# Performance work log

Measured on AMD Instinct MI355X. Metric: run time of the kernel, lower is better.

The kernel has to match this reference:

```python
"""One layer of a bidirectional hybrid encoder trunk.

Layer (sandwich RMSNorm around every sub-layer, macaron half-step FFNs):
  x = x + 1/2 * post1(SwiGLU_1(pre1(x)))
  u = pre_mix(x)
  [c_q | c_kv | k_rope_raw | x_pool | gate_logits] = u @ W_in   (one combined input projection)
  y_attn = MLA(c_q, c_kv, k_rope_raw) @ W_o_attn                 (latent attention, decoupled rotary key)
  y_pool = MultiScalePool(x_pool) @ W_o_pool                      (windows 2/4/8/16, centred, minus token)
  g_attn, g_pool = sigmoid(gate_logits)                           (per-channel gates from the input)
  x = x + post_mix(((g_attn * y_attn) + (g_pool * y_pool)) @ W_out)
  x = x + 1/2 * post2(SwiGLU_2(pre2(x)))
  x = final_norm(x)

Inputs: x (BATCH, SEQ, D_MODEL) float32, positions (BATCH, SEQ) int32, per-layer weights with a
leading DEPTH axis. Output: (BATCH, SEQ, D_MODEL).
"""
import math
import jax, jax.numpy as jnp
from jax import lax

D_MODEL = 1024
BATCH = 8
SEQ = 2048
DEPTH = 1

N_HEADS = 8
QK_NOPE_DIM = 128
QK_ROPE_DIM = 64
V_HEAD_DIM = 128
Q_LORA_RANK = 384
KV_LORA_RANK = 256
ROPE_THETA = 10000.0
Q_BLOCK = 128
POOL_WINDOWS = (2, 4, 8, 16)
POOL_GROUP = 128
POOL_WIDTH = POOL_GROUP * len(POOL_WINDOWS)
D_FF = 2816
MACARON_WEIGHT = 0.5
N_BRANCHES = 2
NORM_EPS = 1e-6
IN_OFFSETS = [
    Q_LORA_RANK,
    Q_LORA_RANK + KV_LORA_RANK,
    Q_LORA_RANK + KV_LORA_RANK + QK_ROPE_DIM,
    Q_LORA_RANK + KV_LORA_RANK + QK_ROPE_DIM + POOL_WIDTH,
]
IN_WIDTH = Q_LORA_RANK + KV_LORA_RANK + QK_ROPE_DIM + POOL_WIDTH + N_BRANCHES * D_MODEL


def _rmsnorm(x, g):
    xf = x.astype(jnp.float32)
    y = xf * lax.rsqrt(jnp.mean(xf * xf, axis=-1, keepdims=True) + NORM_EPS)
    return (y * g.astype(jnp.float32)).astype(x.dtype)


def _swiglu(x, w_gate, w_up, w_down):
    return (jax.nn.silu(x @ w_gate) * (x @ w_up)) @ w_down


def _rope(x, cos, sin):
    half = x.shape[-1] // 2
    x1, x2 = x[..., :half], x[..., half:]
    return jnp.concatenate([x1 * cos - x2 * sin, x2 * cos + x1 * sin], axis=-1)


def _mla(c_q, c_kv, k_r, positions, q_a_norm_g, w_uq, kv_a_norm_g, w_uk, w_uv):
    b, s, _ = c_q.shape
    q = (_rmsnorm(c_q, q_a_norm_g) @ w_uq).reshape(b, s, N_HEADS, QK_NOPE_DIM + QK_ROPE_DIM)
    q_nope, q_rope = q[..., :QK_NOPE_DIM], q[..., QK_NOPE_DIM:]
    c_kv = _rmsnorm(c_kv, kv_a_norm_g)
    k_nope = (c_kv @ w_uk).reshape(b, s, N_HEADS, QK_NOPE_DIM)
    v = (c_kv @ w_uv).reshape(b, s, N_HEADS, V_HEAD_DIM)
    inv_freq = ROPE_THETA ** (-jnp.arange(0, QK_ROPE_DIM, 2, dtype=jnp.float32) / QK_ROPE_DIM)
    ang = positions.astype(jnp.float32)[..., None] * inv_freq
    cos = jnp.cos(ang).astype(c_q.dtype)
    sin = jnp.sin(ang).astype(c_q.dtype)
    k_rope = _rope(k_r, cos, sin)
    q_rope = _rope(q_rope, cos[:, :, None, :], sin[:, :, None, :])
    scale = 1.0 / math.sqrt(QK_NOPE_DIM + QK_ROPE_DIM)
    nb = s // Q_BLOCK

    def to_blocks(t):
        return t.reshape(b, nb, Q_BLOCK, *t.shape[2:]).swapaxes(0, 1)

    def attend(qs):
        qn, qr = qs
        logits = (jnp.einsum('bqhd,bkhd->bhqk', qn, k_nope)
                  + jnp.einsum('bqhd,bkd->bhqk', qr, k_rope))
        p = jax.nn.softmax(logits.astype(jnp.float32) * scale, axis=-1).astype(v.dtype)
        return jnp.einsum('bhqk,bkhd->bqhd', p, v)

    o = lax.map(attend, (to_blocks(q_nope), to_blocks(q_rope)))
    return o.swapaxes(0, 1).reshape(b, s, N_HEADS * V_HEAD_DIM)


def _centred_mean(xg, window):
    s = xg.shape[1]
    xf = xg.astype(jnp.float32)
    csum = jnp.concatenate([jnp.zeros_like(xf[:, :1]), jnp.cumsum(xf, axis=1)], axis=1)
    left = window // 2
    right = window - 1 - left
    t = jnp.arange(s)
    lo = jnp.clip(t - left, 0, s)
    hi = jnp.clip(t + right + 1, 0, s)
    total = jnp.take(csum, hi, axis=1) - jnp.take(csum, lo, axis=1)
    count = (hi - lo).astype(jnp.float32)
    return (total / count[None, :, None]).astype(xg.dtype)


def _pool_mixer(xp, pool_w, pool_scale):
    groups = []
    for gi, w in enumerate(POOL_WINDOWS):
        xg = xp[..., gi * POOL_GROUP:(gi + 1) * POOL_GROUP]
        groups.append(_centred_mean(xg, w) - xg)
    d = jnp.stack(groups, axis=2)
    y = jnp.einsum('bsgc,gcd->bsgd', d, pool_w)
    return y.reshape(xp.shape[0], xp.shape[1], POOL_WIDTH) * pool_scale


def setup_inputs(seed: int = 0) -> dict:
    key = jax.random.key(seed)
    ks = list(jax.random.split(key, 32))

    def dense(k, shape, fan_in):
        return jax.random.normal(k, shape, jnp.float32) * (fan_in ** -0.5)

    def gain(k, shape):
        return 1.0 + 0.05 * jax.random.normal(k, shape, jnp.float32)

    L = DEPTH
    return {
        "x": jax.random.normal(ks[0], (BATCH, SEQ, D_MODEL), jnp.float32),
        "positions": jnp.broadcast_to(jnp.arange(SEQ, dtype=jnp.int32), (BATCH, SEQ)),
        "ffn1_pre_g": gain(ks[1], (L, D_MODEL)),
        "ffn1_w_gate": dense(ks[2], (L, D_MODEL, D_FF), D_MODEL),
        "ffn1_w_up": dense(ks[3], (L, D_MODEL, D_FF), D_MODEL),
        "ffn1_w_down": dense(ks[4], (L, D_FF, D_MODEL), D_FF),
        "ffn1_post_g": gain(ks[5], (L, D_MODEL)),
        "mix_pre_g": gain(ks[6], (L, D_MODEL)),
        "w_in": dense(ks[7], (L, D_MODEL, IN_WIDTH), D_MODEL),
        "q_a_norm_g": gain(ks[8], (L, Q_LORA_RANK)),
        "w_uq": dense(ks[9], (L, Q_LORA_RANK, N_HEADS * (QK_NOPE_DIM + QK_ROPE_DIM)), Q_LORA_RANK),
        "kv_a_norm_g": gain(ks[10], (L, KV_LORA_RANK)),
        "w_uk": dense(ks[11], (L, KV_LORA_RANK, N_HEADS * QK_NOPE_DIM), KV_LORA_RANK),
        "w_uv": dense(ks[12], (L, KV_LORA_RANK, N_HEADS * V_HEAD_DIM), KV_LORA_RANK),
        "w_o_attn": dense(ks[13], (L, N_HEADS * V_HEAD_DIM, D_MODEL), N_HEADS * V_HEAD_DIM),
        "pool_w": dense(ks[14], (L, len(POOL_WINDOWS), POOL_GROUP, POOL_GROUP), POOL_GROUP),
        "pool_scale": gain(ks[15], (L, POOL_WIDTH)),
        "w_o_pool": dense(ks[16], (L, POOL_WIDTH, D_MODEL), POOL_WIDTH),
        "w_out": dense(ks[17], (L, D_MODEL, D_MODEL), D_MODEL),
        "mix_post_g": gain(ks[18], (L, D_MODEL)),
        "ffn2_pre_g": gain(ks[19], (L, D_MODEL)),
        "ffn2_w_gate": dense(ks[20], (L, D_MODEL, D_FF), D_MODEL),
        "ffn2_w_up": dense(ks[21], (L, D_MODEL, D_FF), D_MODEL),
        "ffn2_w_down": dense(ks[22], (L, D_FF, D_MODEL), D_FF),
        "ffn2_post_g": gain(ks[23], (L, D_MODEL)),
        "final_g": gain(ks[24], (L, D_MODEL)),
    }


def reference(x, positions, ffn1_pre_g, ffn1_w_gate, ffn1_w_up, ffn1_w_down, ffn1_post_g,
              mix_pre_g, w_in, q_a_norm_g, w_uq, kv_a_norm_g, w_uk, w_uv, w_o_attn,
              pool_w, pool_scale, w_o_pool, w_out, mix_post_g,
              ffn2_pre_g, ffn2_w_gate, ffn2_w_up, ffn2_w_down, ffn2_post_g, final_g):
    for l in range(DEPTH):
        f1 = _swiglu(_rmsnorm(x, ffn1_pre_g[l]), ffn1_w_gate[l], ffn1_w_up[l], ffn1_w_down[l])
        x = x + MACARON_WEIGHT * _rmsnorm(f1, ffn1_post_g[l])

        u = _rmsnorm(x, mix_pre_g[l])
        z = u @ w_in[l]
        c_q, c_kv, k_r, x_pool, gate_logits = jnp.split(z, IN_OFFSETS, axis=-1)
        y_attn = _mla(c_q, c_kv, k_r, positions, q_a_norm_g[l], w_uq[l],
                      kv_a_norm_g[l], w_uk[l], w_uv[l]) @ w_o_attn[l]
        y_pool = _pool_mixer(x_pool, pool_w[l], pool_scale[l]) @ w_o_pool[l]
        g_attn, g_pool = jnp.split(jax.nn.sigmoid(gate_logits), N_BRANCHES, axis=-1)
        mixed = (g_attn * y_attn + g_pool * y_pool) @ w_out[l]
        x = x + _rmsnorm(mixed, mix_post_g[l])

        f2 = _swiglu(_rmsnorm(x, ffn2_pre_g[l]), ffn2_w_gate[l], ffn2_w_up[l], ffn2_w_down[l])
        x = x + MACARON_WEIGHT * _rmsnorm(f2, ffn2_post_g[l])

        x = _rmsnorm(x, final_g[l])
    return x
```

## Files before the change

kernel.hip:

```cpp
#include <hip/hip_runtime.h>
#include <hip/hip_cooperative_groups.h>
#include <cstdio>
#include <cmath>
#include <cstdint>
namespace cg = cooperative_groups;

#define LAS __attribute__((address_space(3)))
typedef unsigned short bf16_t;
typedef short bf16x8 __attribute__((ext_vector_type(8)));
typedef short s16x4 __attribute__((ext_vector_type(4)));
typedef float f32x2 __attribute__((ext_vector_type(2)));
typedef float f32x4 __attribute__((ext_vector_type(4)));
typedef float f32x16 __attribute__((ext_vector_type(16)));
typedef unsigned u32x4 __attribute__((ext_vector_type(4)));
typedef unsigned u32x2 __attribute__((ext_vector_type(2)));

constexpr int DM = 1024, NB = 8, SEQ = 2048, M = NB * SEQ, NH = 8, QL = 384, KVL = 256, DFF = 2816, INW = 3264;
constexpr float EPS = 1e-6f;
constexpr int NTHREADS = 512, NWAVES = 8;
constexpr int LDS_STAGE = 131072, LDS_BYTES = LDS_STAGE + 16;

constexpr size_t MiB = 1048576;
constexpr size_t OFF_WGU = 0;
constexpr size_t OFF_WD = OFF_WGU + (size_t)5632 * 1024 * 2;
// ... 236 lines not shown
                for (int bj = 0; bj < 2; ++bj) { f32x4 v0 = acc[ai][bj][m][0], v1 = acc[ai][bj][m][1];
                    const int c = col0 + bj * HALF, w = c % 192;
                    if (w >= 128) { const int i0 = (w - 128) >> 1; const f32x4 cs = *(const f32x4*)(TAB + (size_t)row * 64 + i0), sn = *(const f32x4*)(TAB + (size_t)row * 64 + 32 + i0);
                        f32x4 r0, r1;
                        r0[0] = v0[0] * cs[0] - v0[1] * sn[0]; r0[1] = v0[1] * cs[0] + v0[0] * sn[0];
                        r0[2] = v0[2] * cs[1] - v0[3] * sn[1]; r0[3] = v0[3] * cs[1] + v0[2] * sn[1];
                        r1[0] = v1[0] * cs[2] - v1[1] * sn[2]; r1[1] = v1[1] * cs[2] + v1[0] * sn[2];
                        r1[2] = v1[2] * cs[3] - v1[3] * sn[3]; r1[3] = v1[3] * cs[3] + v1[2] * sn[3];
                        v0 = r0; v1 = r1; }
                    u32x4 wv; wv.x = cvt_pk_bf16(v0[0], v0[1]); wv.y = cvt_pk_bf16(v0[2], v0[3]); wv.z = cvt_pk_bf16(v1[0], v1[1]); wv.w = cvt_pk_bf16(v1[2], v1[3]);
                    *(u32x4*)(rowp + bj * HALF) = wv; } }
    }
};
struct EpiT1 {
    static constexpr bool PERM = true, AFTER_DRAIN = false;
    const bf16_t* G; bf16_t* F;
    __device__ __forceinline__ void operator()(const Acc& acc, const Unit& u, int wr, int wc, int fr, int fq) const {
        const int row0 = u.pm * BM + wr * 64 + fr, col0 = u.pn * BM + wc * 32 + 8 * fq;
#pragma unroll
        for (int ai = 0; ai < 2; ++ai)
#pragma unroll
            for (int m = 0; m < 4; ++m) { const int row = row0 + ai * HALF + m * 16;
#pragma unroll
                for (int bj = 0; bj < 2; ++bj) { const f32x4 v0 = acc[ai][bj][m][0], v1 = acc[ai][bj][m][1]; const int c = col0 + bj * HALF;
                    const u32x4 gw = *(const u32x4*)(G + (size_t)row * 2048 + c);
                    u32x4 wv;
                    wv.x = cvt_pk_bf16(v0[0] * bf_lo(gw.x), v0[1] * bf_hi(gw.x)); wv.y = cvt_pk_bf16(v0[2] * bf_lo(gw.y), v0[3] * bf_hi(gw.y));
                    wv.z = cvt_pk_bf16(v1[0] * bf_lo(gw.z), v1[1] * bf_hi(gw.z)); wv.w = cvt_pk_bf16(v1[2] * bf_lo(gw.w), v1[3] * bf_hi(gw.w));
                    *(u32x4*)(F + (size_t)row * 1024 + c) = wv; } }
    }
};
struct EpiMX {
    static constexpr bool PERM = true, AFTER_DRAIN = false;
    const bf16_t* G; const bf16_t* F; bf16_t* MX;
    __device__ __forceinline__ void operator()(const Acc& acc, const Unit& u, int wr, int wc, int fr, int fq) const {
        const int row0 = u.pm * BM + wr * 64 + fr, col0 = u.pn * BM + wc * 32 + 8 * fq;
#pragma unroll
        for (int ai = 0; ai < 2; ++ai)
#pragma unroll
            for (int m = 0; m < 4; ++m) { const int row = row0 + ai * HALF + m * 16;
#pragma unroll
                for (int bj = 0; bj < 2; ++bj) { const f32x4 v0 = acc[ai][bj][m][0], v1 = acc[ai][bj][m][1]; const int c = col0 + bj * HALF;
                    const u32x4 gw = *(const u32x4*)(G + (size_t)row * 2048 + 1024 + c);
                    const u32x4 tw = *(const u32x4*)(F + (size_t)row * 1024 + c);
                    u32x4 wv;
                    wv.x = cvt_pk_bf16(bf_lo(tw.x) + v0[0] * bf_lo(gw.x), bf_hi(tw.x) + v0[1] * bf_hi(gw.x)); wv.y = cvt_pk_bf16(bf_lo(tw.y) + v0[2] * bf_lo(gw.y), bf_hi(tw.y) + v0[3] * bf_hi(gw.y));
                    wv.z = cvt_pk_bf16(bf_lo(tw.z) + v1[0] * bf_lo(gw.z), bf_hi(tw.z) + v1[1] * bf_hi(gw.z)); wv.w = cvt_pk_bf16(bf_lo(tw.w) + v1[2] * bf_lo(gw.w), bf_hi(tw.w) + v1[3] * bf_hi(gw.w));
                    *(u32x4*)(MX + (size_t)row * 1024 + c) = wv; } }
    }
};

struct PanelSumSq {
    float* xbuf;
    unsigned* cnt;
    __device__ __forceinline__ void run(const Acc& v, const Unit& u, int wr, int wc, int fr, int fq, LAS unsigned char* lds, int wid, int lane) const {
        LAS float* P = (LAS float*)lds; LAS float* S = (LAS float*)(lds + 4096);
#pragma unroll
        for (int ai = 0; ai < 2; ++ai)
#pragma unroll
            for (int m = 0; m < 4; ++m) { float q = 0.f;
#pragma unroll
                for (int bj = 0; bj < 2; ++bj)
#pragma unroll
                    for (int n = 0; n < 2; ++n) { const f32x4 x = v[ai][bj][m][n]; q += (x[0] * x[0] + x[1] * x[1]) + (x[2] * x[2] + x[3] * x[3]); }
                q += __shfl_xor(q, 16); q += __shfl_xor(q, 32);
                if (fq == 0) P[(ai * HALF + wr * 64 + m * 16 + fr) * 4 + wc] = q; }
        asm volatile("s_waitcnt lgkmcnt(0)" ::: "memory"); __builtin_amdgcn_s_barrier(); asm volatile("" ::: "memory");
        const int row = wid * 32 + (lane & 31);
        if (lane < 32) { const float t = (P[row * 4 + 0] + P[row * 4 + 1]) + (P[row * 4 + 2] + P[row * 4 + 3]);
            __hip_atomic_store(xbuf + ((size_t)(u.pm * BM + row) * 4 + u.pn), t, __ATOMIC_RELAXED, __HIP_MEMORY_SCOPE_AGENT); }
        asm volatile("s_waitcnt vmcnt(0)" ::: "memory");
        if (lane == 0) __hip_atomic_fetch_add(cnt + 64 * u.pm, 1u, __ATOMIC_RELAXED, __HIP_MEMORY_SCOPE_AGENT);
        if (wid == 0) { unsigned sp = 0u;
            while ((unsigned)__builtin_amdgcn_readfirstlane(__hip_atomic_load(cnt + 64 * u.pm, __ATOMIC_RELAXED, __HIP_MEMORY_SCOPE_AGENT)) < 32u) { __builtin_amdgcn_s_sleep(1); if (++sp > (1u << 22)) break; }
            __builtin_amdgcn_fence(__ATOMIC_ACQUIRE, "agent"); }
        asm volatile("s_waitcnt vmcnt(0) lgkmcnt(0)" ::: "memory"); __builtin_amdgcn_s_barrier(); asm volatile("" ::: "memory");
        if (lane < 32) { const float* slot = xbuf + (size_t)(u.pm * BM + row) * 4; float tot = 0.f;
#pragma unroll
            for (int t = 0; t < 4; ++t) tot += __hip_atomic_load(slot + t, __ATOMIC_RELAXED, __HIP_MEMORY_SCOPE_AGENT);
            S[row] = __builtin_amdgcn_rsqf(tot * (1.f / 1024.f) + EPS); }
        asm volatile("s_waitcnt lgkmcnt(0)" ::: "memory"); __builtin_amdgcn_s_barrier(); asm volatile("" ::: "memory");
    }
};
template <bool FINAL> struct EpiResNorm {
    static constexpr bool PERM = false, AFTER_DRAIN = true;
    const float* base; float* out; bf16_t* xn; float wt; const float* gpost; const float* gnext; PanelSumSq st1, st2;
    __device__ __forceinline__ void operator()(const Acc&, const Unit&, int, int, int, int) const {}
    __device__ __forceinline__ void fused(Acc& acc, const Unit& u, int wr, int wc, int fr, int fq, LAS unsigned char* lds, int wid, int lane) const {
        const LAS float* S = (const LAS float*)(lds + 4096);
        const int col0 = u.pn * BM + wc * 32 + 4 * fq;
        st1.run(acc, u, wr, wc, fr, fq, lds, wid, lane);
#pragma unroll
        for (int ai = 0; ai < 2; ++ai)
#pragma unroll
            for (int m = 0; m < 4; ++m) { const int r = ai * HALF + wr * 64 + m * 16 + fr; const float sr = S[r] * wt; const size_t off = (size_t)(u.pm * BM + r) * 1024 + col0;
#pragma unroll
                for (int bj = 0; bj < 2; ++bj)
#pragma unroll
                    for (int n = 0; n < 2; ++n) { const f32x4 bs = *(const f32x4*)(base + off + bj * HALF + n * 16); const f32x4 g = *(const f32x4*)(gpost + col0 + bj * HALF + n * 16);
                        acc[ai][bj][m][n] = bs + acc[ai][bj][m][n] * g * sr; }
                asm volatile("" : "+v"(acc[ai][0][m][0]), "+v"(acc[ai][0][m][1]), "+v"(acc[ai][1][m][0]), "+v"(acc[ai][1][m][1]));
                if (m & 1) asm volatile("" ::: "memory"); }
        st2.run(acc, u, wr, wc, fr, fq, lds, wid, lane);
#pragma unroll
        for (int ai = 0; ai < 2; ++ai)
#pragma unroll
            for (int m = 0; m < 4; ++m) { const int r = ai * HALF + wr * 64 + m * 16 + fr; const float sr = S[r]; const size_t off = (size_t)(u.pm * BM + r) * 1024 + col0;
#pragma unroll
                for (int bj = 0; bj < 2; ++bj)
#pragma unroll
                    for (int n = 0; n < 2; ++n) { const f32x4 x1 = acc[ai][bj][m][n]; const f32x4 g = *(const f32x4*)(gnext + col0 + bj * HALF + n * 16); const f32x4 o = x1 * g * sr;
                        if (FINAL) *(f32x4*)(out + off + bj * HALF + n * 16) = o;
                        else { *(f32x4*)(out + off + bj * HALF + n * 16) = x1; u32x2 w; w.x = cvt_pk_bf16(o[0], o[1]); w.y = cvt_pk_bf16(o[2], o[3]); *(u32x2*)(xn + off + bj * HALF + n * 16) = w; } }
                asm volatile("" ::: "memory"); }
    }
};
}

namespace att {
constexpr int NW = 8, QBLK = 32, KVBLK = 64;
constexpr float SCALE = 0.07216878364870322f;
constexpr float THR = 8.f;
constexpr int LDQ = 1536, LDKV = 2048, LDKR = 64, LDO = 1024;
constexpr int SHM_V = 64 * 128 * 2, SHM_K = 64 * 128 * 2, SHM_R = 64 * 64 * 2;
constexpr int NQL = 4;
constexpr int OFF_V = 0, OFF_K = 2 * SHM_V, OFF_RP = OFF_K + 2 * SHM_K, OFF_WS = OFF_RP + 2 * SHM_R, OFF_QL = OFF_WS + NW * 64 * 4, SHM_ATTN = OFF_QL + NW * NQL * 1024;
static_assert(SHM_ATTN <= LDS_STAGE, "lds");
#define KSWZ(row, colB) ((row) * 256 + ((colB) ^ (((row) & 15) << 4)))
#define RSWZ(row, colB) ((row) * 128 + ((colB) ^ ((((row) >> 1) & 7) << 4)))
#define SBAR() __builtin_amdgcn_sched_barrier(0)
__device__ __forceinline__ int crow(int r, int hi) { return (r & 3) + 8 * (r >> 2) + 4 * hi; }
__device__ __forceinline__ bf16x8 ld8(const bf16_t* p) { return *reinterpret_cast<const bf16x8*>(p); }

__device__ __forceinline__ void partialSM(f32x16& p0, f32x16& p1, float& m_reg, float& mn, float& alpha) {
    constexpr float C = SCALE * 1.4426950408889634f;
    float pmax = p0[0];
#pragma unroll
    for (int r = 1; r < 16; ++r) pmax = fmaxf(pmax, p0[r]);
#pragma unroll
    for (int r = 0; r < 16; ++r) pmax = fmaxf(pmax, p1[r]);
    { auto rr = __builtin_amdgcn_permlane32_swap(__float_as_uint(pmax), __float_as_uint(pmax), false, false);
      pmax = fmaxf(__uint_as_float(rr[0]), __uint_as_float(rr[1])); }
    if (__builtin_expect(__all(pmax - m_reg <= THR / SCALE), 1)) { mn = m_reg; alpha = 1.f; }
    else { mn = fmaxf(m_reg, pmax); alpha = __builtin_amdgcn_exp2f((m_reg - mn) * C); m_reg = mn; }
    float mnC = -mn * C;
#pragma unroll
    for (int r = 0; r < 16; ++r) p0[r] = fmaf(p0[r], C, mnC);
#pragma unroll
    for (int r = 0; r < 16; ++r) p1[r] = fmaf(p1[r], C, mnC);
#pragma unroll
    for (int r = 0; r < 16; ++r) p0[r] = __builtin_amdgcn_exp2f(p0[r]);
}
__device__ __forceinline__ void finishSM(f32x16& p0, f32x16& p1, float alpha, float& l_reg, bf16x8& pa0, bf16x8& pa1, bf16x8& pa2, bf16x8& pa3) {
#pragma unroll
    for (int r = 0; r < 16; ++r) p1[r] = __builtin_amdgcn_exp2f(p1[r]);
    float ps = 0;
#pragma unroll
    for (int r = 0; r < 16; ++r) ps += p0[r];
#pragma unroll
    for (int r = 0; r < 16; ++r) ps += p1[r];
    { auto rr = __builtin_amdgcn_permlane32_swap(__float_as_uint(ps), __float_as_uint(ps), false, false);
      ps = __uint_as_float(rr[0]) + __uint_as_float(rr[1]); }
    l_reg = l_reg * alpha + ps;
#define PK4(P, BASE, OUT) do { unsigned a0 = cvt_pk_bf16(P[BASE + 0], P[BASE + 1]), a1 = cvt_pk_bf16(P[BASE + 2], P[BASE + 3]);   \
    unsigned b0 = cvt_pk_bf16(P[BASE + 4], P[BASE + 5]), b1 = cvt_pk_bf16(P[BASE + 6], P[BASE + 7]);                              \
    auto r0 = __builtin_amdgcn_permlane32_swap(a0, b0, false, false); auto r1 = __builtin_amdgcn_permlane32_swap(a1, b1, false, false); \
    u32x4 w = {r0[0], r1[0], r0[1], r1[1]}; OUT = *reinterpret_cast<bf16x8*>(&w); } while (0)
    PK4(p0, 0, pa0); PK4(p0, 8, pa1); PK4(p1, 0, pa2); PK4(p1, 8, pa3);
#undef PK4
}
__device__ __forceinline__ void qkt(f32x16& p0, f32x16& p1, const char* Ks, const char* Rs, const bf16x8* qr, const char* ql, int r32, int hi) {
    p0 = f32x16{}; p1 = f32x16{};
#pragma unroll
    for (int d0 = 0; d0 < 8; ++d0) { int cb = (d0 * 16 + hi * 8) * 2;
        bf16x8 b0 = *reinterpret_cast<const bf16x8*>(Ks + KSWZ(r32, cb));
        bf16x8 b1 = *reinterpret_cast<const bf16x8*>(Ks + KSWZ(32 + r32, cb));
        p0 = __builtin_amdgcn_mfma_f32_32x32x16_bf16(b0, qr[d0], p0, 0, 0, 0);
        p1 = __builtin_amdgcn_mfma_f32_32x32x16_bf16(b1, qr[d0], p1, 0, 0, 0); }
#pragma unroll
    for (int d0 = 0; d0 < 4; ++d0) { int cb = (d0 * 16 + hi * 8) * 2;
        bf16x8 b0 = *reinterpret_cast<const bf16x8*>(Rs + RSWZ(r32, cb));
        bf16x8 b1 = *reinterpret_cast<const bf16x8*>(Rs + RSWZ(32 + r32, cb));
        const bf16x8 qv = *reinterpret_cast<const bf16x8*>(ql + d0 * 1024);
        p0 = __builtin_amdgcn_mfma_f32_32x32x16_bf16(b0, qv, p0, 0, 0, 0);
        p1 = __builtin_amdgcn_mfma_f32_32x32x16_bf16(b1, qv, p1, 0, 0, 0); }
}
__device__ __forceinline__ int v_st(int k, int c) { const int kk = (k & ~0xC) | ((k & 4) << 1) | ((k & 8) >> 1); return ((kk >> 3) * 4 + (c >> 5)) * 512 + ((kk & 7) * 32 + (c & 31)) * 2; }
__device__ __forceinline__ int v_rd_base(int lane) { return ((lane & 3) << 3) | (((lane >> 2) & 3) << 6) | (((lane >> 4) & 1) << 5) | (((lane >> 5) & 1) << 8); }
constexpr int v_rd_off(int d0, int ks, int half) { return d0 * 512 + ks * 4096 + half * 2048; }
template <int OFF> __device__ __forceinline__ s16x4 tr_read(int vb) {
    s16x4 r; asm volatile("ds_read_b64_tr_b16 %0, %1 offset:%2" : "=&v"(r) : "v"(vb), "i"(OFF) : "memory"); return r;
}
template <int D0> __device__ __forceinline__ void pv_one(f32x16& od, int vb, bf16x8 pa0, bf16x8 pa1, bf16x8 pa2, bf16x8 pa3) {
    const s16x4 l0 = tr_read<v_rd_off(D0, 0, 0)>(vb), h0 = tr_read<v_rd_off(D0, 0, 1)>(vb), l1 = tr_read<v_rd_off(D0, 1, 0)>(vb), h1 = tr_read<v_rd_off(D0, 1, 1)>(vb);
    const s16x4 l2 = tr_read<v_rd_off(D0, 2, 0)>(vb), h2 = tr_read<v_rd_off(D0, 2, 1)>(vb), l3 = tr_read<v_rd_off(D0, 3, 0)>(vb), h3 = tr_read<v_rd_off(D0, 3, 1)>(vb);
    asm volatile("s_waitcnt lgkmcnt(0)" ::: "memory"); SBAR();
// ... 139 lines not shown
    const int nblk = Nout / 32, nitems = (K / 64) * nblk;
    for (int it = gw; it < nitems; it += NGW) {
        const int kb = it / nblk, nb = it % nblk, k0 = 64 * kb, n0 = 32 * nb, np = n0 + (lane & 31);
        const float* colp;
        if (MODE == TR_PLAIN) colp = W0 + np;
        else if (MODE == TR_GU) { const int t = np >> 8, w = np & 255; colp = (w < 128 ? W0 : W1) + t * 128 + (w & 127); }
        else if (MODE == TR_WIN) colp = np < 1216 ? W0 + np : (np < 1280 ? nullptr : W0 + (np - 64));
        else if (MODE == TR_UQ) { const int h = np / 192, w = np % 192; colp = W0 + (w < 128 ? np : h * 192 + 128 + ((w - 128) >> 1) + ((w - 128) & 1) * 32); }
        else colp = np < 1024 ? W0 + np : W1 + (np - 1024);
        float tv[32];
#pragma unroll
        for (int i = 0; i < 32; ++i) { const int kk = 2 * i + (lane >> 5); tv[i] = colp ? colp[(size_t)(k0 + kk) * Nsrc] : 0.f; }
#pragma unroll
        for (int i = 0; i < 32; ++i) { const int kk = 2 * i + (lane >> 5); scr[kk * 33 + (lane & 31)] = tv[i]; }
        asm volatile("s_waitcnt lgkmcnt(0)" ::: "memory");
        const int c = lane & 7;
#pragma unroll
        for (int j = 0; j < 4; ++j) { const int n = (lane >> 3) + 8 * j; const LAS float* s = scr + (8 * c) * 33 + n;
            u32x4 o; o.x = cvt_pk_bf16(s[0 * 33], s[1 * 33]); o.y = cvt_pk_bf16(s[2 * 33], s[3 * 33]); o.z = cvt_pk_bf16(s[4 * 33], s[5 * 33]); o.w = cvt_pk_bf16(s[6 * 33], s[7 * 33]);
            *(u32x4*)(WT + (size_t)(n0 + n) * K + k0 + 8 * c) = o; }
        asm volatile("s_waitcnt lgkmcnt(0)" ::: "memory");
    }
}

template <int MODE>
__device__ __forceinline__ void rows_phase(const float* xin, const bf16_t* f, float wt, const float* gpost, const float* gnext, float* xout, bf16_t* xn, int gw, int NGW, int lane) {
    for (int row0 = gw; row0 < M; row0 += 2 * NGW) {
        f32x4 xv[2][4]; u32x2 fw[2][4];
#pragma unroll
        for (int r = 0; r < 2; ++r) { const size_t row = (size_t)(row0 + r * NGW);
#pragma unroll
            for (int j = 0; j < 4; ++j) { xv[r][j] = *(const f32x4*)(xin + row * DM + 4 * (lane + 64 * j));
                if (MODE != 0) fw[r][j] = *(const u32x2*)(f + row * DM + 4 * (lane + 64 * j)); } }
#pragma unroll
        for (int r = 0; r < 2; ++r) { const size_t row = (size_t)(row0 + r * NGW);
            if (MODE != 0) {
                f32x4 fv[4]; float ss = 0.f;
#pragma unroll
                for (int j = 0; j < 4; ++j) { fv[j] = (f32x4){bf_lo(fw[r][j].x), bf_hi(fw[r][j].x), bf_lo(fw[r][j].y), bf_hi(fw[r][j].y)}; ss += fv[j].x * fv[j].x + fv[j].y * fv[j].y + fv[j].z * fv[j].z + fv[j].w * fv[j].w; }
                const float rr = wt * __builtin_amdgcn_rsqf(wave_sum(ss) * (1.f / DM) + EPS);
#pragma unroll
                for (int j = 0; j < 4; ++j) { const f32x4 g = *(const f32x4*)(gpost + 4 * (lane + 64 * j)); xv[r][j] = xv[r][j] + fv[j] * g * rr; }
                if (MODE == 1) {
#pragma unroll
                    for (int j = 0; j < 4; ++j) *(f32x4*)(xout + row * DM + 4 * (lane + 64 * j)) = xv[r][j];
                }
            }
            float s2 = 0.f;
#pragma unroll
            for (int j = 0; j < 4; ++j) s2 += xv[r][j].x * xv[r][j].x + xv[r][j].y * xv[r][j].y + xv[r][j].z * xv[r][j].z + xv[r][j].w * xv[r][j].w;
            const float r2 = __builtin_amdgcn_rsqf(wave_sum(s2) * (1.f / DM) + EPS);
#pragma unroll
            for (int j = 0; j < 4; ++j) { const f32x4 g = *(const f32x4*)(gnext + 4 * (lane + 64 * j)); const f32x4 y = xv[r][j] * g * r2;
                if (MODE == 2) *(f32x4*)(xout + row * DM + 4 * (lane + 64 * j)) = y;
                else { u32x2 w; w.x = cvt_pk_bf16(y.x, y.y); w.y = cvt_pk_bf16(y.z, y.w); *(u32x2*)(xn + row * DM + 4 * (lane + 64 * j)) = w; } }
        }
    }
}

__global__ void __launch_bounds__(NTHREADS, 2) fwd_megakernel(Params p) {
    extern __shared__ __attribute__((aligned(16))) unsigned char lds[];
    cg::grid_group grid = cg::this_grid();
    volatile LAS unsigned* bst = (volatile LAS unsigned*)((LAS unsigned char*)lds + LDS_STAGE);
    if (threadIdx.x < 2) bst[threadIdx.x] = 0u;
    __syncthreads();
    const XcdBarrier xbar = xcd_barrier_post((unsigned*)(p.ws + OFF_BAR), bst);
#define GRID_SYNC_CG() do { __builtin_amdgcn_fence(__ATOMIC_RELEASE, "agent"); asm volatile("s_waitcnt vmcnt(0)" ::: "memory"); grid.sync(); \
        __builtin_amdgcn_fence(__ATOMIC_ACQUIRE, "agent"); asm volatile("s_waitcnt vmcnt(0)" ::: "memory"); } while (0)
#define GRID_SYNC() xcd_barrier(xbar)
    const int G = gridDim.x, bid = blockIdx.x, NGW = G * NWAVES;
    LAS unsigned char* ldsl = (LAS unsigned char*)lds;
#define PHASE_IDS() const int tid = fresh_tid(), lane = tid & 63, wave = tid >> 6, gw = bid * NWAVES + wave; LAS float* scr = (LAS float*)(ldsl + wave * 8448); (void)scr; (void)gw; (void)lane
    unsigned char* ws = p.ws;
    bf16_t* Wgu = (bf16_t*)(ws + OFF_WGU); bf16_t* Wd = (bf16_t*)(ws + OFF_WD); bf16_t* Win = (bf16_t*)(ws + OFF_WIN); bf16_t* Wuq = (bf16_t*)(ws + OFF_WUQ);
    bf16_t* Wukv = (bf16_t*)(ws + OFF_WUKV); bf16_t* Woa = (bf16_t*)(ws + OFF_WOA); bf16_t* Wp = (bf16_t*)(ws + OFF_WP); bf16_t* Wout = (bf16_t*)(ws + OFF_WOUT);
    bf16_t* XN = (bf16_t*)(ws + OFF_XN); bf16_t* F = (bf16_t*)(ws + OFF_F); float* ZF = (float*)(ws + OFF_ZF); bf16_t* KV = (bf16_t*)(ws + OFF_KV);
    bf16_t* H = (bf16_t*)(ws + OFF_H); bf16_t* O = (bf16_t*)(ws + OFF_O); bf16_t* CQN = (bf16_t*)(ws + OFF_CQN); bf16_t* CKVN = (bf16_t*)(ws + OFF_CKVN);
    float* TAB = (float*)(ws + OFF_TAB); bf16_t* Q = (bf16_t*)(ws + OFF_Q); bf16_t* KR = (bf16_t*)(ws + OFF_KR); bf16_t* Gt = (bf16_t*)(ws + OFF_G); bf16_t* DP = (bf16_t*)(ws + OFF_DP);
    float* X = p.out;
    float* xbuf0 = (float*)(ws + OFF_XBUF); unsigned* cnt0 = (unsigned*)(ws + OFF_CNT);

    { PHASE_IDS();
    tr_job<TR_GU>(p.f1_wg, p.f1_wu, 1024, DFF, 5632, Wgu, scr, lane, gw, NGW);
    tr_job<TR_PLAIN>(p.f1_wd, nullptr, DFF, 1024, 1024, Wd, scr, lane, gw, NGW);
    rows_phase<0>(p.x, nullptr, 0.f, nullptr, p.f1_pre, nullptr, XN, gw, NGW, lane); }
    if (__builtin_expect(p.out == nullptr, 0)) GRID_SYNC_CG();
    GRID_SYNC();

    pg8::StaticOrder S;
    { pg8::Gemm g{XN, Wgu, M, 5632, 1024}; S.init(M, 5632, G, bid); pg8::EpiSwiGLU E{H}; pg8::gemm_phase(ldsl, g, S, E); }
    {
        const int tail0 = (64 * 22) % G;
        if (tail0 != 0 && bid >= tail0) { PHASE_IDS(); const int tb = bid - tail0, nb = G - tail0, tgw = tb * NWAVES + wave, TNGW = nb * NWAVES;
            tr_job<TR_WIN>(p.w_in, nullptr, 1024, INW, 3328, Win, scr, lane, tgw, TNGW);
            tr_job<TR_UQ>(p.w_uq, nullptr, QL, 1536, 1536, Wuq, scr, lane, tgw, TNGW);
            tr_job<TR_UKV>(p.w_uk, p.w_uv, KVL, 1024, 2048, Wukv, scr, lane, tgw, TNGW);
    }
        else if (tail0 == 0) { PHASE_IDS(); const int tb = bid, nb = G;
            tr_job<TR_WIN>(p.w_in, nullptr, 1024, INW, 3328, Win, scr, lane, gw, NGW);
            tr_job<TR_UQ>(p.w_uq, nullptr, QL, 1536, 1536, Wuq, scr, lane, gw, NGW);
            tr_job<TR_UKV>(p.w_uk, p.w_uv, KVL, 1024, 2048, Wukv, scr, lane, gw, NGW);
    }
    }
    GRID_SYNC();
    { pg8::Gemm g{H, Wd, M, 1024, DFF}; S.init(M, 1024, G, bid);
      pg8::EpiResNorm<false> E{p.x, X, XN, 0.5f, p.f1_post, p.mix_pre, pg8::PanelSumSq{xbuf0, cnt0}, pg8::PanelSumSq{xbuf0 + (size_t)M * 4, cnt0 + 4096}}; pg8::gemm_phase(ldsl, g, S, E); }
    GRID_SYNC();
    { pg8::Gemm g{XN, Win, M, 1280, 1024}; S.init(M, 1280, G, bid); pg8::EpiBf16 E{(bf16_t*)ZF, 1280}; pg8::gemm_phase(ldsl, g, S, E); }
    {
        const int tail0 = (64 * 5) % G; PHASE_IDS();
        if (tail0 != 0 && bid >= tail0) { const int tgw = (bid - tail0) * NWAVES + wave, TNGW = (G - tail0) * NWAVES;
            tr_job<TR_GU>(p.f2_wg, p.f2_wu, 1024, DFF, 5632, Wgu, scr, lane, tgw, TNGW);
            tr_job<TR_PLAIN>(p.f2_wd, nullptr, DFF, 1024, 1024, Wd, scr, lane, tgw, TNGW); }
        else if (tail0 == 0) { tr_job<TR_GU>(p.f2_wg, p.f2_wu, 1024, DFF, 5632, Wgu, scr, lane, gw, NGW); tr_job<TR_PLAIN>(p.f2_wd, nullptr, DFF, 1024, 1024, Wd, scr, lane, gw, NGW); }
    }
    GRID_SYNC();
    { PHASE_IDS();
    const bf16_t* ZB = (const bf16_t*)ZF;
    const int t_g = lane >> 4, wnd = 2 << t_g;
    for (int k = 0; k < M / (NWAVES * 256); ++k) { const int row = gw * (M / (NWAVES * 256)) + k;
        const bf16_t* z = ZB + (size_t)row * 1280;
        const u32x4 qa = *(const u32x4*)(z + 8 * lane);
        u32x4 qb = (u32x4){0u, 0u, 0u, 0u}; if (lane < 16) qb = *(const u32x4*)(z + 512 + 8 * lane);
        const u32x4 pc = *(const u32x4*)(z + 704 + 8 * lane);
        float kx1 = 0.f, kx2 = 0.f; int pos = 0;
        if (lane < 32) { kx1 = bf_lo((unsigned)z[640 + lane]); kx2 = bf_lo((unsigned)z[672 + lane]); pos = p.pos[row]; }
        const int t = row & (SEQ - 1), lo = max(t - (wnd >> 1), 0), hi = min(t + wnd - (wnd >> 1), SEQ);
        float sacc[8];
#pragma unroll
        for (int i = 0; i < 8; ++i) sacc[i] = 0.f;
#pragma unroll
        for (int hb = 0; hb < 2; ++hb) { u32x4 nb[8]; float wv[8];
#pragma unroll
            for (int d = 0; d < 8; ++d) { const int tt = t - 8 + hb * 8 + d; const bool ok = (tt >= lo) && (tt < hi); wv[d] = ok ? 1.f : 0.f;
                nb[d] = *(const u32x4*)(z + 704 + 8 * lane + (long)(ok ? (tt - t) : 0) * 1280); }
#pragma unroll
            for (int d = 0; d < 8; ++d) { sacc[0] = fmaf(wv[d], bf_lo(nb[d].x), sacc[0]); sacc[1] = fmaf(wv[d], bf_hi(nb[d].x), sacc[1]); sacc[2] = fmaf(wv[d], bf_lo(nb[d].y), sacc[2]); sacc[3] = fmaf(wv[d], bf_hi(nb[d].y), sacc[3]);
                sacc[4] = fmaf(wv[d], bf_lo(nb[d].z), sacc[4]); sacc[5] = fmaf(wv[d], bf_hi(nb[d].z), sacc[5]); sacc[6] = fmaf(wv[d], bf_lo(nb[d].w), sacc[6]); sacc[7] = fmaf(wv[d], bf_hi(nb[d].w), sacc[7]); } }
        {
            const float inv = 1.f / (float)(hi - lo);
            u32x4 w; w.x = cvt_pk_bf16(sacc[0] * inv - bf_lo(pc.x), sacc[1] * inv - bf_hi(pc.x)); w.y = cvt_pk_bf16(sacc[2] * inv - bf_lo(pc.y), sacc[3] * inv - bf_hi(pc.y));
            w.z = cvt_pk_bf16(sacc[4] * inv - bf_lo(pc.z), sacc[5] * inv - bf_hi(pc.z)); w.w = cvt_pk_bf16(sacc[6] * inv - bf_lo(pc.w), sacc[7] * inv - bf_hi(pc.w));
            *(u32x4*)(DP + (size_t)row * 512 + 8 * lane) = w; }
        {
            float va[8] = {bf_lo(qa.x), bf_hi(qa.x), bf_lo(qa.y), bf_hi(qa.y), bf_lo(qa.z), bf_hi(qa.z), bf_lo(qa.w), bf_hi(qa.w)};
            float vb[8] = {bf_lo(qb.x), bf_hi(qb.x), bf_lo(qb.y), bf_hi(qb.y), bf_lo(qb.z), bf_hi(qb.z), bf_lo(qb.w), bf_hi(qb.w)};
            float sa = 0.f, sb = 0.f;
#pragma unroll
            for (int i = 0; i < 8; ++i) { sa = fmaf(va[i], va[i], sa); sb = fmaf(vb[i], vb[i], sb); }
            const float ssq = wave_sum(lane < 48 ? sa : 0.f), sskv = wave_sum((lane >= 48 ? sa : 0.f) + sb);
            const float rq = __builtin_amdgcn_rsqf(ssq * (1.f / QL) + EPS), rkv = __builtin_amdgcn_rsqf(sskv * (1.f / KVL) + EPS);
            const float* ga = lane < 48 ? p.qa_g + 8 * lane : p.kva_g + 8 * (lane - 48); const float ra = lane < 48 ? rq : rkv;
            const f32x4 g0 = *(const f32x4*)ga, g1 = *(const f32x4*)(ga + 4);
            u32x4 w; w.x = cvt_pk_bf16(va[0] * g0.x * ra, va[1] * g0.y * ra); w.y = cvt_pk_bf16(va[2] * g0.z * ra, va[3] * g0.w * ra); w.z = cvt_pk_bf16(va[4] * g1.x * ra, va[5] * g1.y * ra); w.w = cvt_pk_bf16(va[6] * g1.z * ra, va[7] * g1.w * ra);
            bf16_t* dst = lane < 48 ? CQN + (size_t)row * QL + 8 * lane : CKVN + (size_t)row * KVL + 8 * (lane - 48);
            *(u32x4*)dst = w;
            if (lane < 16) { const f32x4 h0 = *(const f32x4*)(p.kva_g + 128 + 8 * lane), h1 = *(const f32x4*)(p.kva_g + 132 + 8 * lane);
                u32x4 w2; w2.x = cvt_pk_bf16(vb[0] * h0.x * rkv, vb[1] * h0.y * rkv); w2.y = cvt_pk_bf16(vb[2] * h0.z * rkv, vb[3] * h0.w * rkv); w2.z = cvt_pk_bf16(vb[4] * h1.x * rkv, vb[5] * h1.y * rkv); w2.w = cvt_pk_bf16(vb[6] * h1.z * rkv, vb[7] * h1.w * rkv);
                *(u32x4*)(CKVN + (size_t)row * KVL + 128 + 8 * lane) = w2; }
        }
        if (lane < 32) {
            const float ang = (float)pos * p.inv_freq[lane];
            const double ad = (double)ang; const double kq = rint(ad * 0.15915494309189535); const float red = (float)(ad - kq * 6.283185307179586);
            const float cs = __cosf(red), sn = __sinf(red);
            TAB[(size_t)row * 64 + lane] = cs; TAB[(size_t)row * 64 + 32 + lane] = sn;
            *(unsigned*)(KR + (size_t)row * 64 + 2 * lane) = cvt_pk_bf16(kx1 * cs - kx2 * sn, kx2 * cs + kx1 * sn);
        }
    } }
    GRID_SYNC();
    { pg8::Gemm g{CQN, Wuq, M, 1536, QL}; S.init(M, 1536, G, bid); pg8::EpiQ E{Q, TAB}; pg8::gemm_phase(ldsl, g, S, E); }
    {
        const int tail0 = (64 * 6) % G;
        if (tail0 != 0 && bid >= tail0) { PHASE_IDS(); const int tb = bid - tail0, nb = G - tail0, tgw = tb * NWAVES + wave, TNGW = nb * NWAVES;
            tr_job<TR_PLAIN>(p.w_oa, nullptr, 1024, 1024, 1024, Woa, scr, lane, tgw, TNGW);
            tr_job<TR_PLAIN>(p.w_out, nullptr, 1024, 1024, 1024, Wout, scr, lane, tgw, TNGW);
    for (int idx = tb * NTHREADS + tid; idx < 65536; idx += nb * NTHREADS) {
            const int n = idx & 1023, c8 = idx >> 10, g = c8 >> 4, cb = (c8 & 15) * 8;
            float a[8];
    #pragma unroll
            for (int i = 0; i < 8; ++i) a[i] = 0.f;
            for (int j0 = 0; j0 < 128; j0 += 8) { float w[8]; f32x4 pw[8][2];
    #pragma unroll
                for (int jj = 0; jj < 8; ++jj) w[jj] = p.w_op[(size_t)(g * 128 + j0 + jj) * 1024 + n] * p.pool_scale[g * 128 + j0 + jj];
    #pragma unroll
                for (int i = 0; i < 8; ++i) { pw[i][0] = *(const f32x4*)(p.pool_w + (size_t)(g * 128 + cb + i) * 128 + j0); pw[i][1] = *(const f32x4*)(p.pool_w + (size_t)(g * 128 + cb + i) * 128 + j0 + 4); }
    #pragma unroll
                for (int i = 0; i < 8; ++i)
    #pragma unroll
                    for (int jj = 0; jj < 8; ++jj) a[i] = fmaf(pw[i][jj >> 2][jj & 3], w[jj], a[i]); }
            u32x4 o; o.x = cvt_pk_bf16(a[0], a[1]); o.y = cvt_pk_bf16(a[2], a[3]); o.z = cvt_pk_bf16(a[4], a[5]); o.w = cvt_pk_bf16(a[6], a[7]);
            *(u32x4*)(Wp + (size_t)n * 512 + c8 * 8) = o;
        }
        }
        else if (tail0 == 0) { PHASE_IDS(); const int tb = bid, nb = G;
            tr_job<TR_PLAIN>(p.w_oa, nullptr, 1024, 1024, 1024, Woa, scr, lane, gw, NGW);
            tr_job<TR_PLAIN>(p.w_out, nullptr, 1024, 1024, 1024, Wout, scr, lane, gw, NGW);
    for (int idx = tb * NTHREADS + tid; idx < 65536; idx += nb * NTHREADS) {
            const int n = idx & 1023, c8 = idx >> 10, g = c8 >> 4, cb = (c8 & 15) * 8;
            float a[8];
    #pragma unroll
            for (int i = 0; i < 8; ++i) a[i] = 0.f;
            for (int j0 = 0; j0 < 128; j0 += 8) { float w[8]; f32x4 pw[8][2];
    #pragma unroll
                for (int jj = 0; jj < 8; ++jj) w[jj] = p.w_op[(size_t)(g * 128 + j0 + jj) * 1024 + n] * p.pool_scale[g * 128 + j0 + jj];
    #pragma unroll
                for (int i = 0; i < 8; ++i) { pw[i][0] = *(const f32x4*)(p.pool_w + (size_t)(g * 128 + cb + i) * 128 + j0); pw[i][1] = *(const f32x4*)(p.pool_w + (size_t)(g * 128 + cb + i) * 128 + j0 + 4); }
    #pragma unroll
                for (int i = 0; i < 8; ++i)
    #pragma unroll
                    for (int jj = 0; jj < 8; ++jj) a[i] = fmaf(pw[i][jj >> 2][jj & 3], w[jj], a[i]); }
            u32x4 o; o.x = cvt_pk_bf16(a[0], a[1]); o.y = cvt_pk_bf16(a[2], a[3]); o.z = cvt_pk_bf16(a[4], a[5]); o.w = cvt_pk_bf16(a[6], a[7]);
            *(u32x4*)(Wp + (size_t)n * 512 + c8 * 8) = o;
        }
        }
    }
    { pg8::Gemm g{CKVN, Wukv, M, 2048, KVL}; S.init(M, 2048, G, bid); pg8::EpiBf16 E{KV, 2048}; pg8::gemm_phase(ldsl, g, S, E); }
    GRID_SYNC();
    {
        const int vcu = (bid & 7) * (G >> 3) + (bid >> 3);
        for (int it = vcu; it < NB * NH * (SEQ / 256); it += G) {
            const int qb = it & 7, h = (it >> 3) & 7, b = it >> 6;
            const size_t tok0 = (size_t)b * SEQ;
            att::attn_body(Q + (tok0 + qb * 256) * 1536 + h * 192, KV + tok0 * 2048 + h * 128, KR + tok0 * 64, KV + tok0 * 2048 + 1024 + h * 128,
                           O + (tok0 + qb * 256) * 1024 + h * 128, SEQ, (char*)lds);
            __syncthreads();
        }
    }
    GRID_SYNC();
    { pg8::Gemm g{XN, Win + (size_t)1280 * 1024, M, 2048, 1024}; pg8::GateOrder GO; GO.s.init(M, 1024, G, bid); pg8::EpiGate E{Gt}; pg8::gemm_phase(ldsl, g, GO, E); }
    { pg8::Gemm g{O, Woa, M, 1024, 1024}; S.init(M, 1024, G, bid); pg8::EpiT1 E{Gt, F}; pg8::gemm_phase(ldsl, g, S, E); }
    { pg8::Gemm g{DP, Wp, M, 1024, 512}; S.init(M, 1024, G, bid); pg8::EpiMX E{Gt, F, XN}; pg8::gemm_phase(ldsl, g, S, E); }
    GRID_SYNC();
    { pg8::Gemm g{XN, Wout, M, 1024, 1024}; S.init(M, 1024, G, bid);
      pg8::EpiResNorm<false> E{X, X, XN, 1.0f, p.mix_post, p.f2_pre, pg8::PanelSumSq{xbuf0 + (size_t)M * 8, cnt0 + 2 * 4096}, pg8::PanelSumSq{xbuf0 + (size_t)M * 12, cnt0 + 3 * 4096}}; pg8::gemm_phase(ldsl, g, S, E); }
    GRID_SYNC();
    { pg8::Gemm g{XN, Wgu, M, 5632, 1024}; S.init(M, 5632, G, bid); pg8::EpiSwiGLU E{H}; pg8::gemm_phase(ldsl, g, S, E); }
    GRID_SYNC();
    { pg8::Gemm g{H, Wd, M, 1024, DFF}; S.init(M, 1024, G, bid);
      pg8::EpiResNorm<true> E{X, X, nullptr, 0.5f, p.f2_post, p.final_g, pg8::PanelSumSq{xbuf0 + (size_t)M * 16, cnt0 + 4 * 4096}, pg8::PanelSumSq{xbuf0 + (size_t)M * 20, cnt0 + 5 * 4096}}; pg8::gemm_phase(ldsl, g, S, E); }
}

extern "C" void kernel_launch(void* const* d_in, const int* in_sizes, int n_in, void* d_out, int out_size, void* d_ws, size_t ws_size, hipStream_t stream) {
    static int grid_blocks = 0;
    if (grid_blocks == 0) {
        if (n_in != 26 || in_sizes[0] != M * DM || out_size != M * DM || ws_size < WS_END) { fprintf(stderr, "kernel_launch: shape mismatch n_in %d in0 %d out %d ws %zu\n", n_in, n_in > 0 ? in_sizes[0] : -1, out_size, ws_size); grid_blocks = -1; return; }
        int dev = 0, cus = 0, per_cu = 0;
        (void)hipGetDevice(&dev);
        (void)hipDeviceGetAttribute(&cus, hipDeviceAttributeMultiprocessorCount, dev);
        if (hipFuncSetAttribute((const void*)fwd_megakernel, hipFuncAttributeMaxDynamicSharedMemorySize, LDS_BYTES) != hipSuccess) { fprintf(stderr, "kernel_launch: hipFuncSetAttribute failed\n"); grid_blocks = -1; return; }
        if (hipOccupancyMaxActiveBlocksPerMultiprocessor(&per_cu, (const void*)fwd_megakernel, NTHREADS, LDS_BYTES) != hipSuccess || per_cu < 1) { fprintf(stderr, "kernel_launch: occupancy query failed (%d)\n", per_cu); (void)hipGetLastError(); per_cu = 1; }
        grid_blocks = cus * 1;
        if (grid_blocks != 256) { fprintf(stderr, "kernel_launch: built for 256 CUs (one workgroup each), device has %d\n", cus); grid_blocks = -1; return; }
    }
    if (grid_blocks < 0) return;
    Params p{};
    p.x = (const float*)d_in[0]; p.pos = (const int*)d_in[1];
    p.f1_pre = (const float*)d_in[2]; p.f1_wg = (const float*)d_in[3]; p.f1_wu = (const float*)d_in[4]; p.f1_wd = (const float*)d_in[5]; p.f1_post = (const float*)d_in[6];
    p.mix_pre = (const float*)d_in[7]; p.w_in = (const float*)d_in[8]; p.qa_g = (const float*)d_in[9]; p.w_uq = (const float*)d_in[10]; p.kva_g = (const float*)d_in[11];
    p.w_uk = (const float*)d_in[12]; p.w_uv = (const float*)d_in[13]; p.w_oa = (const float*)d_in[14]; p.pool_w = (const float*)d_in[15]; p.pool_scale = (const float*)d_in[16];
    p.w_op = (const float*)d_in[17]; p.w_out = (const float*)d_in[18]; p.mix_post = (const float*)d_in[19];
    p.f2_pre = (const float*)d_in[20]; p.f2_wg = (const float*)d_in[21]; p.f2_wu = (const float*)d_in[22]; p.f2_wd = (const float*)d_in[23]; p.f2_post = (const float*)d_in[24]; p.final_g = (const float*)d_in[25];
    p.out = (float*)d_out; p.ws = (unsigned char*)d_ws;
    for (int i = 0; i < 32; ++i) p.inv_freq[i] = (float)pow(10000.0, -(2.0 * i) / 64.0);
    if (hipMemsetAsync((char*)d_ws + OFF_BAR, 0, CTL_BYTES, stream) != hipSuccess) { fprintf(stderr, "kernel_launch: memset failed\n"); return; }
    void* args[] = {&p};
    hipError_t e = hipLaunchCooperativeKernel((const void*)fwd_megakernel, dim3(grid_blocks), dim3(NTHREADS), args, LDS_BYTES, stream);
    if (e != hipSuccess) fprintf(stderr, "cooperative launch failed: %s (grid %d)\n", hipGetErrorString(e), grid_blocks);
}
```

Measured before the change: 1.126 ms.

## Store intermediate residual stream as bf16 and move Wd transpose to tail blocks

The residual stream kept between sub-layers is now written as bf16 into the output buffer's upper half per panel, instead of fp32. Later residual epilogues read that bf16 copy, and only the final epilogue writes fp32. The epilogue uses the PERM layout with 8-wide contiguous columns per lane, so it can issue 16-byte bf16 loads and stores. The Wd weight transpose moves from the first phase into the tail-block transpose work. This cuts residual memory traffic and rebalances the first phase, at the cost of bf16 rounding error in the residual path and a reliance on PERM column ordering being consistent with the accumulator layout.

```diff
diff --git a/kernel.hip b/kernel.hip
--- a/kernel.hip
+++ b/kernel.hip
@@ -342,36 +342,39 @@
         asm volatile("s_waitcnt lgkmcnt(0)" ::: "memory"); __builtin_amdgcn_s_barrier(); asm volatile("" ::: "memory");
     }
 };
-template <bool FINAL> struct EpiResNorm {
-    static constexpr bool PERM = false, AFTER_DRAIN = true;
-    const float* base; float* out; bf16_t* xn; float wt; const float* gpost; const float* gnext; PanelSumSq st1, st2;
+template <bool FINAL, bool BASEF32> struct EpiResNorm {
+    static constexpr bool PERM = true, AFTER_DRAIN = true;
+    const float* basef; bf16_t* xb; float* outf; bf16_t* xn; float wt; const float* gpost; const float* gnext; PanelSumSq st1, st2;
     __device__ __forceinline__ void operator()(const Acc&, const Unit&, int, int, int, int) const {}
     __device__ __forceinline__ void fused(Acc& acc, const Unit& u, int wr, int wc, int fr, int fq, LAS unsigned char* lds, int wid, int lane) const {
         const LAS float* S = (const LAS float*)(lds + 4096);
-        const int col0 = u.pn * BM + wc * 32 + 4 * fq;
+        const int col0 = u.pn * BM + wc * 32 + 8 * fq;
         st1.run(acc, u, wr, wc, fr, fq, lds, wid, lane);
 #pragma unroll
         for (int ai = 0; ai < 2; ++ai)
 #pragma unroll
-            for (int m = 0; m < 4; ++m) { const int r = ai * HALF + wr * 64 + m * 16 + fr; const float sr = S[r] * wt; const size_t off = (size_t)(u.pm * BM + r) * 1024 + col0;
-#pragma unroll
-                for (int bj = 0; bj < 2; ++bj)
-#pragma unroll
-                    for (int n = 0; n < 2; ++n) { const f32x4 bs = *(const f32x4*)(base + off + bj * HALF + n * 16); const f32x4 g = *(const f32x4*)(gpost + col0 + bj * HALF + n * 16);
-                        acc[ai][bj][m][n] = bs + acc[ai][bj][m][n] * g * sr; }
+            for (int m = 0; m < 4; ++m) { const int r = ai * HALF + wr * 64 + m * 16 + fr; const float sr = S[r] * wt;
+                const size_t off = (size_t)(u.pm * BM + r) * 1024 + col0, xoff = (size_t)u.pm * 524288 + 262144 + (size_t)r * 1024 + col0;
+#pragma unroll
+                for (int bj = 0; bj < 2; ++bj) { f32x4 b0, b1;
+                    if (BASEF32) { b0 = *(const f32x4*)(basef + off + bj * HALF); b1 = *(const f32x4*)(basef + off + bj * HALF + 4); }
+                    else { const u32x4 w = *(const u32x4*)(xb + xoff + bj * HALF); b0 = (f32x4){bf_lo(w.x), bf_hi(w.x), bf_lo(w.y), bf_hi(w.y)}; b1 = (f32x4){bf_lo(w.z), bf_hi(w.z), bf_lo(w.w), bf_hi(w.w)}; }
+                    const f32x4 g0 = *(const f32x4*)(gpost + col0 + bj * HALF), g1 = *(const f32x4*)(gpost + col0 + bj * HALF + 4);
+                    acc[ai][bj][m][0] = b0 + acc[ai][bj][m][0] * g0 * sr; acc[ai][bj][m][1] = b1 + acc[ai][bj][m][1] * g1 * sr; }
                 asm volatile("" : "+v"(acc[ai][0][m][0]), "+v"(acc[ai][0][m][1]), "+v"(acc[ai][1][m][0]), "+v"(acc[ai][1][m][1]));
                 if (m & 1) asm volatile("" ::: "memory"); }
         st2.run(acc, u, wr, wc, fr, fq, lds, wid, lane);
 #pragma unroll
         for (int ai = 0; ai < 2; ++ai)
 #pragma unroll
-            for (int m = 0; m < 4; ++m) { const int r = ai * HALF + wr * 64 + m * 16 + fr; const float sr = S[r]; const size_t off = (size_t)(u.pm * BM + r) * 1024 + col0;
-#pragma unroll
-                for (int bj = 0; bj < 2; ++bj)
-#pragma unroll
-                    for (int n = 0; n < 2; ++n) { const f32x4 x1 = acc[ai][bj][m][n]; const f32x4 g = *(const f32x4*)(gnext + col0 + bj * HALF + n * 16); const f32x4 o = x1 * g * sr;
-                        if (FINAL) *(f32x4*)(out + off + bj * HALF + n * 16) = o;
-                        else { *(f32x4*)(out + off + bj * HALF + n * 16) = x1; u32x2 w; w.x = cvt_pk_bf16(o[0], o[1]); w.y = cvt_pk_bf16(o[2], o[3]); *(u32x2*)(xn + off + bj * HALF + n * 16) = w; } }
+            for (int m = 0; m < 4; ++m) { const int r = ai * HALF + wr * 64 + m * 16 + fr; const float sr = S[r];
+                const size_t off = (size_t)(u.pm * BM + r) * 1024 + col0, xoff = (size_t)u.pm * 524288 + 262144 + (size_t)r * 1024 + col0;
+#pragma unroll
+                for (int bj = 0; bj < 2; ++bj) { const f32x4 x0 = acc[ai][bj][m][0], x1 = acc[ai][bj][m][1];
+                    const f32x4 g0 = *(const f32x4*)(gnext + col0 + bj * HALF), g1 = *(const f32x4*)(gnext + col0 + bj * HALF + 4); const f32x4 o0 = x0 * g0 * sr, o1 = x1 * g1 * sr;
+                    if (FINAL) { *(f32x4*)(outf + off + bj * HALF) = o0; *(f32x4*)(outf + off + bj * HALF + 4) = o1; }
+                    else { u32x4 wx; wx.x = cvt_pk_bf16(x0[0], x0[1]); wx.y = cvt_pk_bf16(x0[2], x0[3]); wx.z = cvt_pk_bf16(x1[0], x1[1]); wx.w = cvt_pk_bf16(x1[2], x1[3]); *(u32x4*)(xb + xoff + bj * HALF) = wx;
+                           u32x4 w; w.x = cvt_pk_bf16(o0[0], o0[1]); w.y = cvt_pk_bf16(o0[2], o0[3]); w.z = cvt_pk_bf16(o1[0], o1[1]); w.w = cvt_pk_bf16(o1[2], o1[3]); *(u32x4*)(xn + off + bj * HALF) = w; } }
                 asm volatile("" ::: "memory"); }
     }
 };
@@ -677,7 +680,6 @@
 
     { PHASE_IDS();
     tr_job<TR_GU>(p.f1_wg, p.f1_wu, 1024, DFF, 5632, Wgu, scr, lane, gw, NGW);
-    tr_job<TR_PLAIN>(p.f1_wd, nullptr, DFF, 1024, 1024, Wd, scr, lane, gw, NGW);
     rows_phase<0>(p.x, nullptr, 0.f, nullptr, p.f1_pre, nullptr, XN, gw, NGW, lane); }
     if (__builtin_expect(p.out == nullptr, 0)) GRID_SYNC_CG();
     GRID_SYNC();
@@ -687,11 +689,13 @@
     {
         const int tail0 = (64 * 22) % G;
         if (tail0 != 0 && bid >= tail0) { PHASE_IDS(); const int tb = bid - tail0, nb = G - tail0, tgw = tb * NWAVES + wave, TNGW = nb * NWAVES;
+            tr_job<TR_PLAIN>(p.f1_wd, nullptr, DFF, 1024, 1024, Wd, scr, lane, tgw, TNGW);
             tr_job<TR_WIN>(p.w_in, nullptr, 1024, INW, 3328, Win, scr, lane, tgw, TNGW);
             tr_job<TR_UQ>(p.w_uq, nullptr, QL, 1536, 1536, Wuq, scr, lane, tgw, TNGW);
             tr_job<TR_UKV>(p.w_uk, p.w_uv, KVL, 1024, 2048, Wukv, scr, lane, tgw, TNGW);
     }
         else if (tail0 == 0) { PHASE_IDS(); const int tb = bid, nb = G;
+            tr_job<TR_PLAIN>(p.f1_wd, nullptr, DFF, 1024, 1024, Wd, scr, lane, gw, NGW);
             tr_job<TR_WIN>(p.w_in, nullptr, 1024, INW, 3328, Win, scr, lane, gw, NGW);
             tr_job<TR_UQ>(p.w_uq, nullptr, QL, 1536, 1536, Wuq, scr, lane, gw, NGW);
             tr_job<TR_UKV>(p.w_uk, p.w_uv, KVL, 1024, 2048, Wukv, scr, lane, gw, NGW);
@@ -699,7 +703,7 @@
     }
     GRID_SYNC();
     { pg8::Gemm g{H, Wd, M, 1024, DFF}; S.init(M, 1024, G, bid);
-      pg8::EpiResNorm<false> E{p.x, X, XN, 0.5f, p.f1_post, p.mix_pre, pg8::PanelSumSq{xbuf0, cnt0}, pg8::PanelSumSq{xbuf0 + (size_t)M * 4, cnt0 + 4096}}; pg8::gemm_phase(ldsl, g, S, E); }
+      pg8::EpiResNorm<false, true> E{p.x, (bf16_t*)X, nullptr, XN, 0.5f, p.f1_post, p.mix_pre, pg8::PanelSumSq{xbuf0, cnt0}, pg8::PanelSumSq{xbuf0 + (size_t)M * 4, cnt0 + 4096}}; pg8::gemm_phase(ldsl, g, S, E); }
     GRID_SYNC();
     { pg8::Gemm g{XN, Win, M, 1280, 1024}; S.init(M, 1280, G, bid); pg8::EpiBf16 E{(bf16_t*)ZF, 1280}; pg8::gemm_phase(ldsl, g, S, E); }
     {
@@ -827,12 +831,12 @@
     { pg8::Gemm g{DP, Wp, M, 1024, 512}; S.init(M, 1024, G, bid); pg8::EpiMX E{Gt, F, XN}; pg8::gemm_phase(ldsl, g, S, E); }
     GRID_SYNC();
     { pg8::Gemm g{XN, Wout, M, 1024, 1024}; S.init(M, 1024, G, bid);
-      pg8::EpiResNorm<false> E{X, X, XN, 1.0f, p.mix_post, p.f2_pre, pg8::PanelSumSq{xbuf0 + (size_t)M * 8, cnt0 + 2 * 4096}, pg8::PanelSumSq{xbuf0 + (size_t)M * 12, cnt0 + 3 * 4096}}; pg8::gemm_phase(ldsl, g, S, E); }
+      pg8::EpiResNorm<false, false> E{nullptr, (bf16_t*)X, nullptr, XN, 1.0f, p.mix_post, p.f2_pre, pg8::PanelSumSq{xbuf0 + (size_t)M * 8, cnt0 + 2 * 4096}, pg8::PanelSumSq{xbuf0 + (size_t)M * 12, cnt0 + 3 * 4096}}; pg8::gemm_phase(ldsl, g, S, E); }
     GRID_SYNC();
     { pg8::Gemm g{XN, Wgu, M, 5632, 1024}; S.init(M, 5632, G, bid); pg8::EpiSwiGLU E{H}; pg8::gemm_phase(ldsl, g, S, E); }
     GRID_SYNC();
     { pg8::Gemm g{H, Wd, M, 1024, DFF}; S.init(M, 1024, G, bid);
-      pg8::EpiResNorm<true> E{X, X, nullptr, 0.5f, p.f2_post, p.final_g, pg8::PanelSumSq{xbuf0 + (size_t)M * 16, cnt0 + 4 * 4096}, pg8::PanelSumSq{xbuf0 + (size_t)M * 20, cnt0 + 5 * 4096}}; pg8::gemm_phase(ldsl, g, S, E); }
+      pg8::EpiResNorm<true, false> E{nullptr, (bf16_t*)X, X, nullptr, 0.5f, p.f2_post, p.final_g, pg8::PanelSumSq{xbuf0 + (size_t)M * 16, cnt0 + 4 * 4096}, pg8::PanelSumSq{xbuf0 + (size_t)M * 20, cnt0 + 5 * 4096}}; pg8::gemm_phase(ldsl, g, S, E); }
 }
 
 extern "C" void kernel_launch(void* const* d_in, const int* in_sizes, int n_in, void* d_out, int out_size, void* d_ws, size_t ws_size, hipStream_t stream) {
```

Measured after the change: 1.111 ms. No clear change (-1.3%).
